# Kernel optimization log

Measured on AMD Instinct MI355X. Metric: run time of the kernel, lower is better.

## Reference

```python
"""Two layers of a hybrid decoder trunk with Hymba-style parallel head groups.

Each layer (sandwich RMSNorm around both sub-layers):
  h   = RMSNorm_pre(x)
  one combined input projection h @ w_in -> columns partitioned into
     [attn q | attn k | attn v | ret q | ret k | ret v | ret gate]
  group A: sliding-window (128) GQA with learned per-head sinks, partial rotary
           (first quarter of head dims, theta 500000), banded 128-blocks
  group B: multi-scale retention (RetNet), chunkwise recurrent form, own rotary,
           per-head RMSNorm, swish output gate
  concat(group A, group B) @ w_out -> RMSNorm_post -> add to residual
  then gated MLP with causal depthwise conv (width 3) after the up-projection,
  GELU-gated, down-projection, RMSNorm_post, add to residual.

Inputs:  x (BATCH, SEQ, D_MODEL) float32, positions (BATCH, SEQ) int32, per-layer
         stacked weights (leading dim DEPTH).
Output:  (BATCH, SEQ, D_MODEL).
"""
import jax, jax.numpy as jnp
from jax import lax

D_MODEL = 2048
BATCH = 4
SEQ = 4096
DEPTH = 2

D_ATTN = D_MODEL // 2
ATTN_HEAD_DIM = 64
N_Q_HEADS = D_ATTN // ATTN_HEAD_DIM
N_KV_HEADS = 4
WINDOW = 128
BLOCK = 128
ROPE_DIM = ATTN_HEAD_DIM // 4
ROPE_THETA = 500000.0

D_RET = D_MODEL - D_ATTN
RET_HEADS = 4
RET_HEAD_DIM = D_RET // RET_HEADS
RET_CHUNK = 128
RET_THETA = 10000.0

D_KV = N_KV_HEADS * ATTN_HEAD_DIM
D_IN = D_ATTN + 2 * D_KV + 4 * D_RET
D_MIX = D_ATTN + D_RET

D_FF = 5632
CONV_W = 3
EPS = 1e-6
NEG_INF = -1e30


def _rms_norm(x, w):
    xf = x.astype(jnp.float32)
    y = xf * lax.rsqrt(jnp.mean(xf * xf, axis=-1, keepdims=True) + EPS)
    return (y * w.astype(jnp.float32)).astype(x.dtype)


def _rope(x, positions, rot_dim, theta):
    half = rot_dim // 2
    inv = jnp.power(jnp.float32(theta), -jnp.arange(half, dtype=jnp.float32) / half)
    ang = positions.astype(jnp.float32)[..., None] * inv
    cos = jnp.cos(ang)[:, :, None, :].astype(x.dtype)
    sin = jnp.sin(ang)[:, :, None, :].astype(x.dtype)
    x1 = x[..., :half]
    x2 = x[..., half:rot_dim]
    return jnp.concatenate([x1 * cos - x2 * sin, x2 * cos + x1 * sin, x[..., rot_dim:]], axis=-1)


def _swa_sink_attention(q, k, v, sinks):
    B, S, Hq, dh = q.shape
    Hkv = k.shape[2]
    G = Hq // Hkv
    nb = S // BLOCK
    qb = q.reshape(B, nb, BLOCK, Hkv, G, dh)

    def band(t):
        tp = jnp.pad(t, ((0, 0), (BLOCK, 0), (0, 0), (0, 0)))
        tb = tp.reshape(B, nb + 1, BLOCK, Hkv, dh)
        return jnp.concatenate([tb[:, :-1], tb[:, 1:]], axis=2)

    kb = band(k)
    vb = band(v)
    s = jnp.einsum('bnqhgd,bnkhd->bhgnqk', qb, kb).astype(jnp.float32) * (dh ** -0.5)
    qi = jnp.arange(BLOCK)[:, None]
    kj = jnp.arange(2 * BLOCK)[None, :]
    diff = BLOCK + qi - kj
    key_pos = jnp.arange(nb)[:, None, None] * BLOCK + kj[None] - BLOCK
    mask = ((diff >= 0) & (diff < WINDOW))[None] & (key_pos >= 0)
    s = jnp.where(mask, s, NEG_INF)
    sink = sinks.astype(jnp.float32).reshape(Hkv, G)[None, :, :, None, None, None]
    m = jnp.maximum(jnp.max(s, axis=-1, keepdims=True), sink)
    p = jnp.exp(s - m)
    denom = jnp.sum(p, axis=-1, keepdims=True) + jnp.exp(sink - m)
    p = (p / denom).astype(v.dtype)
    o = jnp.einsum('bhgnqk,bnkhd->bnqhgd', p, vb)
    return o.reshape(B, S, Hq * dh)


def _retention(q, k, v):
    B, S, H, d = q.shape
    dv = v.shape[-1]
    nc = S // RET_CHUNK
    q = q.astype(jnp.float32)
    k = k.astype(jnp.float32) * (d ** -0.5)
    v = v.astype(jnp.float32)
    lg = jnp.log(1.0 - jnp.power(2.0, -5.0 - jnp.arange(H, dtype=jnp.float32)))
    idx = jnp.arange(RET_CHUNK, dtype=jnp.float32)
    rel = idx[:, None] - idx[None, :]
    intra = jnp.where(rel >= 0, jnp.exp(lg[:, None, None] * jnp.maximum(rel, 0.0)), 0.0)
    q_dec = jnp.exp(lg[:, None] * (idx + 1.0))[..., None]
    k_dec = jnp.exp(lg[:, None] * (RET_CHUNK - 1.0 - idx))[..., None]
    chunk_dec = jnp.exp(lg * RET_CHUNK)[:, None, None]

    def to_chunks(t):
        return t.reshape(B, nc, RET_CHUNK, H, t.shape[-1]).transpose(1, 0, 3, 2, 4)

    def step(state, xs):
        qc, kc, vc = xs
        inner = jnp.einsum('bhij,bhjd->bhid', jnp.einsum('bhid,bhjd->bhij', qc, kc) * intra, vc)
        cross = jnp.einsum('bhid,bhde->bhie', qc * q_dec, state)
        state = state * chunk_dec + jnp.einsum('bhjd,bhje->bhde', kc * k_dec, vc)
        return state, inner + cross

    state0 = jnp.zeros((B, H, d, dv), jnp.float32)
    _, o = lax.scan(step, state0, (to_chunks(q), to_chunks(k), to_chunks(v)))
    return o.transpose(1, 0, 3, 2, 4).reshape(B, S, H, dv)


def _causal_dwconv(u, w, b):
    S = u.shape[1]
    up = jnp.pad(u, ((0, 0), (CONV_W - 1, 0), (0, 0)))
    y = b.astype(u.dtype)
    for kk in range(CONV_W):
        y = y + up[:, kk:kk + S] * w[kk]
    return y


def setup_inputs(seed: int = 0) -> dict:
    key = jax.random.key(seed)
    ks = jax.random.split(key, 16)
    f32 = jnp.float32
    x = jax.random.normal(ks[0], (BATCH, SEQ, D_MODEL), f32)
    positions = jnp.broadcast_to(jnp.arange(SEQ, dtype=jnp.int32), (BATCH, SEQ))
    w_in = jax.random.normal(ks[1], (DEPTH, D_MODEL, D_IN), f32) * D_MODEL ** -0.5
    w_out = jax.random.normal(ks[2], (DEPTH, D_MIX, D_MODEL), f32) * D_MIX ** -0.5
    w_up = jax.random.normal(ks[3], (DEPTH, D_MODEL, 2 * D_FF), f32) * D_MODEL ** -0.5
    w_down = jax.random.normal(ks[4], (DEPTH, D_FF, D_MODEL), f32) * D_FF ** -0.5
    conv_w = jax.random.normal(ks[5], (DEPTH, CONV_W, 2 * D_FF), f32) * CONV_W ** -0.5
    conv_b = jax.random.normal(ks[6], (DEPTH, 2 * D_FF), f32) * 0.02
    attn_sinks = jax.random.normal(ks[7], (DEPTH, N_Q_HEADS), f32) * 0.5
    def gain(k, shape):
        return 1.0 + 0.02 * jax.random.normal(k, shape, f32)
    pre_mix_norm = gain(ks[8], (DEPTH, D_MODEL))
    post_mix_norm = gain(ks[9], (DEPTH, D_MODEL))
    attn_out_norm = gain(ks[10], (DEPTH, D_ATTN))
    ret_out_norm = gain(ks[11], (DEPTH, RET_HEADS, RET_HEAD_DIM))
    pre_ffn_norm = gain(ks[12], (DEPTH, D_MODEL))
    post_ffn_norm = gain(ks[13], (DEPTH, D_MODEL))
    return {"x": x, "positions": positions, "w_in": w_in, "w_out": w_out,
            "w_up": w_up, "w_down": w_down, "conv_w": conv_w, "conv_b": conv_b,
            "attn_sinks": attn_sinks, "pre_mix_norm": pre_mix_norm,
            "post_mix_norm": post_mix_norm, "attn_out_norm": attn_out_norm,
            "ret_out_norm": ret_out_norm, "pre_ffn_norm": pre_ffn_norm,
            "post_ffn_norm": post_ffn_norm}


def reference(x, positions, w_in, w_out, w_up, w_down, conv_w, conv_b, attn_sinks,
              pre_mix_norm, post_mix_norm, attn_out_norm, ret_out_norm,
              pre_ffn_norm, post_ffn_norm):
    B, S, _ = x.shape
    split_at = [D_ATTN, D_ATTN + D_KV, D_ATTN + 2 * D_KV,
                D_ATTN + 2 * D_KV + D_RET, D_ATTN + 2 * D_KV + 2 * D_RET,
                D_ATTN + 2 * D_KV + 3 * D_RET]
    for l in range(DEPTH):
        h = _rms_norm(x, pre_mix_norm[l])
        proj = h @ w_in[l]
        qa, ka, va, qr, kr, vr, gr = jnp.split(proj, split_at, axis=-1)
        qa = _rope(qa.reshape(B, S, N_Q_HEADS, ATTN_HEAD_DIM), positions, ROPE_DIM, ROPE_THETA)
        ka = _rope(ka.reshape(B, S, N_KV_HEADS, ATTN_HEAD_DIM), positions, ROPE_DIM, ROPE_THETA)
        va = va.reshape(B, S, N_KV_HEADS, ATTN_HEAD_DIM)
        ya = _swa_sink_attention(qa, ka, va, attn_sinks[l])
        ya = _rms_norm(ya, attn_out_norm[l])
        qr = _rope(qr.reshape(B, S, RET_HEADS, RET_HEAD_DIM), positions, RET_HEAD_DIM, RET_THETA)
        kr = _rope(kr.reshape(B, S, RET_HEADS, RET_HEAD_DIM), positions, RET_HEAD_DIM, RET_THETA)
        vr = vr.reshape(B, S, RET_HEADS, RET_HEAD_DIM)
        yr = _rms_norm(_retention(qr, kr, vr), ret_out_norm[l]).astype(x.dtype)
        yr = yr.reshape(B, S, D_RET) * jax.nn.silu(gr)
        mix = jnp.concatenate([ya, yr], axis=-1) @ w_out[l]
        x = x + _rms_norm(mix, post_mix_norm[l])
        h = _rms_norm(x, pre_ffn_norm[l])
        u = _causal_dwconv(h @ w_up[l], conv_w[l], conv_b[l])
        a, g = jnp.split(u, 2, axis=-1)
        f = (jax.nn.gelu(a, approximate=True) * g) @ w_down[l]
        x = x + _rms_norm(f, post_ffn_norm[l])
    return x
```

## Files before the change

kernel.hip:

```cpp
#include <hip/hip_runtime.h>
#include <hip/hip_cooperative_groups.h>
#include <cstdio>
namespace cg = cooperative_groups;

#ifndef MK_SINGLE
#define MK_SINGLE 1
#endif

#ifndef DBG_MASK
#define DBG_MASK 1023
#endif
#define LAS __attribute__((address_space(3)))
#define GAS __attribute__((address_space(1)))
typedef unsigned short bf16_t;
typedef short bf16x8 __attribute__((ext_vector_type(8)));
typedef short s16x4 __attribute__((ext_vector_type(4)));
typedef float f32x4 __attribute__((ext_vector_type(4)));
typedef float f32x16 __attribute__((ext_vector_type(16)));
typedef unsigned u32x4 __attribute__((ext_vector_type(4)));
typedef unsigned u32x2 __attribute__((ext_vector_type(2)));

constexpr int BATCH = 4, SEQ = 4096, DM = 2048, M = BATCH * SEQ, DIN = 5632, DFF = 5632, NUP = 11264, DEPTH = 2;
constexpr int C_QA = 0, C_KA = 1024, C_VA = 1280, C_QR = 1536, C_KR = 2560, C_VR = 3584, C_GR = 4608;
constexpr float EPS = 1e-6f;
// ... 88 lines not shown
        const int Ra = Epi::AROWPERM ? (128 * (R >> 6) + 8 * (R & 15) + ((R >> 4) & 3)) : R;
        voffA[i] = (unsigned)(Ra * K + C) * 2u; voffB[i] = (unsigned)(Rb * K + C) * 2u; }
    const size_t kstep = (size_t)(BK * 2);
    const size_t hstepB = (size_t)HALF * K * 2;
    const size_t hstepA = Epi::AROWPERM ? (size_t)4 * K * 2 : (size_t)HALF * K * 2;
    const size_t tstep = (size_t)BM * K * 2;
    const unsigned ldsw = (unsigned)wid * 1024u;
    const int aoff = lds_byte(wr * 64 + fr, fq * 8), boff = lds_byte(wc * 32 + fr, fq * 8);
#define PG8_SA(b, h) (((b) * 2 + (h)) * HTB)
#define PG8_SB(b, h) ((4 + (b) * 2 + (h)) * HTB)
#define PG8_STAGE(bufoff, gbase, voff) do { _Pragma("unroll") for (int _i = 0; _i < 2; ++_i) \
        __builtin_amdgcn_global_load_lds((const unsigned*)((const char*)(gbase) + (voff)[_i]), (LAS unsigned*)(lds + (bufoff) + ldsw + _i * 8192), 16, 0, 0); } while (0)
#define PG8_LDA(dst, b, h) do { _Pragma("unroll") for (int m = 0; m < 4; ++m) _Pragma("unroll") for (int k = 0; k < 2; ++k) dst[m][k] = *(const LAS bf16x8*)(lds + PG8_SA(b, h) + aoff + m * 2048 + k * 1024); } while (0)
#define PG8_LDB(dst, b, h) do { _Pragma("unroll") for (int n = 0; n < 2; ++n) _Pragma("unroll") for (int k = 0; k < 2; ++k) dst[n][k] = *(const LAS bf16x8*)(lds + PG8_SB(b, h) + boff + n * 2048 + k * 1024); } while (0)
#define PG8_MMA(ai, bj, At, Bt) do { __builtin_amdgcn_s_setprio(1); _Pragma("unroll") for (int m = 0; m < 4; ++m) _Pragma("unroll") for (int n = 0; n < 2; ++n) _Pragma("unroll") for (int k = 0; k < 2; ++k) \
        acc[ai][bj][m][n] = __builtin_amdgcn_mfma_f32_16x16x32_bf16(Bt[n][k], At[m][k], acc[ai][bj][m][n], 0, 0, 0); __builtin_amdgcn_s_setprio(0); } while (0)
#define PG8_WAIT_V(n) asm volatile("s_waitcnt vmcnt(" #n ")" ::: "memory")
#define PG8_WAIT_L(n) asm volatile("s_waitcnt lgkmcnt(" #n ")" ::: "memory")
#define PG8_BAR __builtin_amdgcn_s_barrier()
#define PG8_SCHED __builtin_amdgcn_sched_barrier(0)
    Unit cur, nxt; int ui = 0;
    if (!S.next(0, cur)) return;
    f32x4 acc[2][2][4][2];
#pragma unroll
    for (int a = 0; a < 2; ++a)
#pragma unroll
        for (int b = 0; b < 2; ++b)
#pragma unroll
            for (int m = 0; m < 4; ++m)
#pragma unroll
                for (int n = 0; n < 2; ++n) acc[a][b][m][n] = (f32x4){0.f, 0.f, 0.f, 0.f};
    bf16x8 At[4][2], B0[2][2], B1[2][2];
    const char* cA = (const char*)g.A + (size_t)cur.pm * tstep; const char* cB = (const char*)g.Bt + (size_t)cur.pn * tstep;
    f32x4 pre = E.prefetch(cur, wc, lane);
    if constexpr (SP2) {
        PG8_STAGE(PG8_SB(0, 0), cB, voffB); PG8_STAGE(PG8_SB(0, 1), cB + hstepB, voffB); PG8_STAGE(PG8_SA(0, 0), cA, voffA); PG8_STAGE(PG8_SA(0, 1), cA + hstepA, voffA);
        if (wr == 1) PG8_BAR;
        PG8_WAIT_V(2); PG8_BAR;
        PG8_STAGE(PG8_SB(1, 0), cB + kstep, voffB); PG8_STAGE(PG8_SA(1, 0), cA + kstep, voffA); PG8_STAGE(PG8_SB(1, 1), cB + hstepB + kstep, voffB);
        PG8_WAIT_V(6); PG8_BAR;
    } else {
    PG8_STAGE(PG8_SB(0, 0), cB, voffB); PG8_STAGE(PG8_SA(0, 0), cA, voffA); PG8_STAGE(PG8_SB(0, 1), cB + hstepB, voffB); PG8_STAGE(PG8_SA(0, 1), cA + hstepA, voffA);
    if (wr == 1) PG8_BAR;
    PG8_WAIT_V(4); PG8_BAR;
    PG8_STAGE(PG8_SB(1, 0), cB + kstep, voffB); PG8_STAGE(PG8_SA(1, 0), cA + kstep, voffA); PG8_STAGE(PG8_SB(1, 1), cB + hstepB + kstep, voffB);
    PG8_WAIT_V(6); PG8_BAR;
    }
    for (;;) {
        const bool has_next = S.next(ui + 1, nxt);
        const char* nA = has_next ? (const char*)g.A + (size_t)nxt.pm * tstep : cA; const char* nB = has_next ? (const char*)g.Bt + (size_t)nxt.pn * tstep : cB;
        for (int t = 0; t < nt; t += 2) {
            const bool last = (t == nt - 2);
            const char* a1 = cA + (size_t)(t + 1) * kstep;
            const char* a2 = last ? nA : cA + (size_t)(t + 2) * kstep; const char* b2 = last ? nB : cB + (size_t)(t + 2) * kstep;
            const char* a3 = a2 + kstep; const char* b3 = b2 + kstep;
            if constexpr (SP2) {
            PG8_LDB(B0, 0, 0); PG8_LDB(B1, 0, 1); PG8_SCHED; PG8_LDA(At, 0, 0); PG8_STAGE(PG8_SA(1, 1), a1 + hstepA, voffA);
            PG8_WAIT_V(8); PG8_WAIT_L(0); PG8_BAR; PG8_MMA(0, 0, At, B0); PG8_MMA(0, 1, At, B1); PG8_BAR; PG8_SCHED;
            PG8_LDA(At, 0, 1); PG8_STAGE(PG8_SB(0, 0), b2, voffB); PG8_STAGE(PG8_SB(0, 1), b2 + hstepB, voffB); PG8_STAGE(PG8_SA(0, 0), a2, voffA);
            PG8_WAIT_V(8); PG8_WAIT_L(0); PG8_BAR; PG8_MMA(1, 0, At, B0); PG8_MMA(1, 1, At, B1); PG8_BAR; PG8_SCHED;
            PG8_LDB(B0, 1, 0); PG8_LDB(B1, 1, 1); PG8_SCHED; PG8_LDA(At, 1, 0); PG8_STAGE(PG8_SA(0, 1), a2 + hstepA, voffA);
            PG8_WAIT_V(8); PG8_WAIT_L(0); PG8_BAR; PG8_MMA(0, 0, At, B0); PG8_MMA(0, 1, At, B1); PG8_BAR; PG8_SCHED;
            PG8_LDA(At, 1, 1); PG8_STAGE(PG8_SB(1, 0), b3, voffB); PG8_STAGE(PG8_SB(1, 1), b3 + hstepB, voffB); PG8_STAGE(PG8_SA(1, 0), a3, voffA);
            PG8_WAIT_V(8); PG8_WAIT_L(0); PG8_BAR; PG8_MMA(1, 0, At, B0); PG8_MMA(1, 1, At, B1); PG8_BAR; PG8_SCHED;
            } else {
            PG8_LDB(B0, 0, 0); PG8_SCHED; PG8_LDA(At, 0, 0); PG8_STAGE(PG8_SA(1, 1), a1 + hstepA, voffA);
            PG8_WAIT_L(8); PG8_BAR; PG8_WAIT_L(0); PG8_MMA(0, 0, At, B0); PG8_BAR; PG8_SCHED;
            PG8_LDB(B1, 0, 1); PG8_STAGE(PG8_SB(0, 0), b2, voffB);
            PG8_BAR; PG8_WAIT_L(0); PG8_MMA(0, 1, At, B1); PG8_BAR;
            PG8_LDA(At, 0, 1); PG8_STAGE(PG8_SA(0, 0), a2, voffA);
            PG8_BAR; PG8_WAIT_L(0); PG8_MMA(1, 0, At, B0); PG8_BAR; PG8_SCHED;
            PG8_STAGE(PG8_SB(0, 1), b2 + hstepB, voffB);
            PG8_WAIT_V(6); PG8_BAR; PG8_MMA(1, 1, At, B1); PG8_BAR;
            PG8_LDB(B0, 1, 0); PG8_SCHED; PG8_LDA(At, 1, 0); PG8_STAGE(PG8_SA(0, 1), a2 + hstepA, voffA);
            PG8_WAIT_L(8); PG8_BAR; PG8_WAIT_L(0); PG8_MMA(0, 0, At, B0); PG8_BAR; PG8_SCHED;
            PG8_LDB(B1, 1, 1); PG8_STAGE(PG8_SB(1, 0), b3, voffB);
            PG8_BAR; PG8_WAIT_L(0); PG8_MMA(0, 1, At, B1); PG8_BAR;
            PG8_LDA(At, 1, 1); PG8_STAGE(PG8_SA(1, 0), a3, voffA);
            PG8_BAR; PG8_WAIT_L(0); PG8_MMA(1, 0, At, B0); PG8_BAR; PG8_SCHED;
            PG8_STAGE(PG8_SB(1, 1), b3 + hstepB, voffB);
            PG8_WAIT_V(6); PG8_BAR; PG8_MMA(1, 1, At, B1); PG8_BAR;
            }
        }
        if constexpr (ALIGN_EPI) { if (wr == 0) PG8_BAR; }
        E(acc, cur, wr, wc, fr, fq, pre, lds);
        if (!has_next) break;
        pre = E.prefetch(nxt, wc, lane);
#pragma unroll
        for (int a = 0; a < 2; ++a)
#pragma unroll
            for (int b = 0; b < 2; ++b)
#pragma unroll
                for (int m = 0; m < 4; ++m)
#pragma unroll
                    for (int n = 0; n < 2; ++n) acc[a][b][m][n] = (f32x4){0.f, 0.f, 0.f, 0.f};
        cur = nxt; cA = nA; cB = nB; ++ui;
        if constexpr (ALIGN_EPI) { if (wr == 1) PG8_BAR; }
    }
    PG8_WAIT_V(0);
    if constexpr (!ALIGN_EPI) { if (wr == 0) PG8_BAR; }
    PG8_BAR;
#undef PG8_SA
#undef PG8_SB
#undef PG8_STAGE
#undef PG8_LDA
#undef PG8_LDB
#undef PG8_MMA
#undef PG8_WAIT_V
#undef PG8_WAIT_L
#undef PG8_BAR
#undef PG8_SCHED
}

struct EpiF32 {
    static constexpr bool PERM = false, AROWPERM = false;
    float* C; int ldc;
    __device__ __forceinline__ f32x4 prefetch(const Unit&, int, int) const { return (f32x4){0.f, 0.f, 0.f, 0.f}; }
    __device__ __forceinline__ void operator()(const f32x4 (&acc)[2][2][4][2], const Unit& u, int wr, int wc, int fr, int fq, const f32x4&, LAS unsigned char*) const {
        const int row0 = u.pm * BM + wr * 64 + fr, col0 = u.pn * BM + wc * 32 + 4 * fq;
#pragma unroll
        for (int ai = 0; ai < 2; ++ai)
#pragma unroll
            for (int m = 0; m < 4; ++m) { float* rowp = C + (size_t)(row0 + ai * HALF + m * 16) * ldc + col0;
#pragma unroll
                for (int bj = 0; bj < 2; ++bj)
#pragma unroll
                    for (int n = 0; n < 2; ++n) *(f32x4*)(rowp + bj * HALF + n * 16) = acc[ai][bj][m][n]; }
    }
};

struct EpiBf16 {
    static constexpr bool PERM = true, AROWPERM = false;
    bf16_t* O; int ldc;
    __device__ __forceinline__ f32x4 prefetch(const Unit&, int, int) const { return (f32x4){0.f, 0.f, 0.f, 0.f}; }
    __device__ __forceinline__ void operator()(const f32x4 (&acc)[2][2][4][2], const Unit& u, int wr, int wc, int fr, int fq, const f32x4&, LAS unsigned char*) const {
        const int row0 = u.pm * BM + wr * 64 + fr, col0 = u.pn * BM + wc * 32 + 8 * fq;
#pragma unroll
        for (int ai = 0; ai < 2; ++ai)
#pragma unroll
            for (int m = 0; m < 4; ++m) { bf16_t* rowp = O + (size_t)(row0 + ai * HALF + m * 16) * ldc + col0;
#pragma unroll
                for (int bj = 0; bj < 2; ++bj) { const f32x4 v0 = acc[ai][bj][m][0], v1 = acc[ai][bj][m][1];
                    u32x4 w; w.x = pk_bf16(v0[0], v0[1]); w.y = pk_bf16(v0[2], v0[3]); w.z = pk_bf16(v1[0], v1[1]); w.w = pk_bf16(v1[2], v1[3]);
                    *(u32x4*)(rowp + bj * HALF) = w; } }
    }
};

struct EpiProj {
    static constexpr bool PERM = true, AROWPERM = false;
    bf16_t* O; const float* ropeA; const float* ropeR;
    __device__ __forceinline__ f32x4 prefetch(const Unit&, int, int) const { return (f32x4){0.f, 0.f, 0.f, 0.f}; }
    __device__ __forceinline__ void operator()(f32x4 (&acc)[2][2][4][2], const Unit& u, int wr, int wc, int fr, int fq, const f32x4&, LAS unsigned char*) const {
        const int pn = u.pn;
        const int rbase = u.pm * BM + wr * 64 + fr;
        const int cbase = pn * BM + wc * 32 + 8 * fq;
        if (pn <= 4) {
            const float sc = pn < 4 ? 0.125f : 1.0f;
            const bool ropew = (wc & 1) == 0;
#pragma unroll
            for (int ai = 0; ai < 2; ++ai)
#pragma unroll
                for (int m = 0; m < 4; ++m) {
                    const int row = rbase + ai * HALF + m * 16;
                    if (ropew) {
                        const f32x4* tp = (const f32x4*)(ropeA + (size_t)row * 16);
                        const f32x4 cs[2] = {tp[0], tp[1]}; const f32x4 sn[2] = {tp[2], tp[3]};
#pragma unroll
                        for (int bj = 0; bj < 2; ++bj)
#pragma unroll
                            for (int n = 0; n < 2; ++n)
#pragma unroll
                                for (int j = 0; j < 4; ++j) {
                                    const float own = acc[ai][bj][m][n][j]; const float par = __shfl_xor(own, 16);
                                    const float c = cs[n][j], s = sn[n][j];
                                    const float r0 = own * c - par * s, r1 = own * c + par * s;
                                    acc[ai][bj][m][n][j] = (fq == 0) ? r0 : ((fq == 1) ? r1 : own);
                                }
                    }
#pragma unroll
                    for (int bj = 0; bj < 2; ++bj) {
                        const f32x4 v0 = acc[ai][bj][m][0] * sc, v1 = acc[ai][bj][m][1] * sc;
                        u32x4 w; w.x = pk_bf16(v0[0], v0[1]); w.y = pk_bf16(v0[2], v0[3]); w.z = pk_bf16(v1[0], v1[1]); w.w = pk_bf16(v1[2], v1[3]);
                        *(u32x4*)(O + (size_t)row * DIN + cbase + bj * HALF) = w;
                    }
                }
// ... 18 lines not shown
                        acc[ai][1][m][n] = (x2 * cs[n] + x1 * sn[n]) * dec;
                    }
#pragma unroll
                    for (int bj = 0; bj < 2; ++bj) {
                        const f32x4 v0 = acc[ai][bj][m][0], v1 = acc[ai][bj][m][1];
                        u32x4 w; w.x = pk_bf16(v0[0], v0[1]); w.y = pk_bf16(v0[2], v0[3]); w.z = pk_bf16(v1[0], v1[1]); w.w = pk_bf16(v1[2], v1[3]);
                        *(u32x4*)(O + (size_t)row * DIN + cbase + bj * HALF) = w;
                    }
                }
        } else {
            const bool gate = pn >= 18;
#pragma unroll
            for (int ai = 0; ai < 2; ++ai)
#pragma unroll
                for (int m = 0; m < 4; ++m) {
                    const int row = rbase + ai * HALF + m * 16;
#pragma unroll
                    for (int bj = 0; bj < 2; ++bj) {
                        f32x4 v0 = acc[ai][bj][m][0], v1 = acc[ai][bj][m][1];
                        if (gate) {
#pragma unroll
                            for (int j = 0; j < 4; ++j) { v0[j] = silu_f(v0[j]); v1[j] = silu_f(v1[j]); }
                        }
                        u32x4 w; w.x = pk_bf16(v0[0], v0[1]); w.y = pk_bf16(v0[2], v0[3]); w.z = pk_bf16(v1[0], v1[1]); w.w = pk_bf16(v1[2], v1[3]);
                        *(u32x4*)(O + (size_t)row * DIN + cbase + bj * HALF) = w;
                    }
                }
        }
    }
};

struct EpiUpConv {
    static constexpr bool PERM = true, AROWPERM = true;
    bf16_t* ACT; float* EDGE; const float* cw; const float* cb;
    __device__ __forceinline__ f32x4 prefetch(const Unit& u, int wc, int lane) const {
        const int k = lane >> 4, part = (lane >> 3) & 1, c = 4 * (lane & 7);
        const float* p = (k < 3 ? cw + (size_t)k * NUP : cb) + part * DFF + u.pn * 128 + wc * 32 + c;
        return *(const f32x4*)p;
    }
    __device__ __forceinline__ void operator()(const f32x4 (&acc)[2][2][4][2], const Unit& u, int wr, int wc, int fr, int fq, const f32x4& pre, LAS unsigned char* lds) const {
        const int lane = fq * 16 + fr;
        LAS float* wl = (LAS float*)(lds + STAGE_BYTES + (wr * 4 + wc) * 1024);
        *(LAS f32x4*)(wl + 4 * lane) = pre;
        const int rowh = u.pm * BM + wr * HALF;
        const int hidx = rowh >> 7;
#pragma unroll
        for (int n = 0; n < 2; ++n) {
            const int ca = u.pn * 128 + wc * 32 + 8 * fq + 4 * n;
            const LAS float* wq = wl + 8 * fq + 4 * n;
            const f32x4 wa0 = *(const LAS f32x4*)(wq), wa1 = *(const LAS f32x4*)(wq + 64), wa2 = *(const LAS f32x4*)(wq + 128), ba = *(const LAS f32x4*)(wq + 192);
            const f32x4 wg0 = *(const LAS f32x4*)(wq + 32), wg1 = *(const LAS f32x4*)(wq + 96), wg2 = *(const LAS f32x4*)(wq + 160), bg = *(const LAS f32x4*)(wq + 224);
            const f32x4 a6 = acc[1][0][2][n], a7 = acc[1][0][3][n], g6 = acc[1][1][2][n], g7 = acc[1][1][3][n];
            f32x4 pa6, pa7, pg6, pg7;
#pragma unroll
            for (int j = 0; j < 4; ++j) { pa6[j] = dpp_ror<0x121>(a6[j]); pa7[j] = dpp_ror<0x121>(a7[j]); pg6[j] = dpp_ror<0x121>(g6[j]); pg7[j] = dpp_ror<0x121>(g7[j]); }
#pragma unroll
            for (int gi = 0; gi < 8; ++gi) {
                const f32x4 a = acc[gi >> 2][0][gi & 3][n], g = acc[gi >> 2][1][gi & 3][n];
                const f32x4 am1 = gi >= 1 ? acc[(gi - 1 + 8) % 8 >> 2][0][(gi - 1 + 8) % 8 & 3][n] : pa7;
                const f32x4 gm1 = gi >= 1 ? acc[(gi - 1 + 8) % 8 >> 2][1][(gi - 1 + 8) % 8 & 3][n] : pg7;
                const f32x4 am2 = gi >= 2 ? acc[(gi - 2 + 8) % 8 >> 2][0][(gi - 2 + 8) % 8 & 3][n] : (gi == 1 ? pa7 : pa6);
                const f32x4 gm2 = gi >= 2 ? acc[(gi - 2 + 8) % 8 >> 2][1][(gi - 2 + 8) % 8 & 3][n] : (gi == 1 ? pg7 : pg6);
                const f32x4 ua = wa0 * am2 + wa1 * am1 + wa2 * a + ba;
                const f32x4 ug = wg0 * gm2 + wg1 * gm1 + wg2 * g + bg;
                const int row = rowh + 8 * fr + gi;
                if (!(gi < 2 && fr == 0)) {
                    u32x2 w; w.x = pk_bf16(gelu_tanh(ua[0]) * ug[0], gelu_tanh(ua[1]) * ug[1]); w.y = pk_bf16(gelu_tanh(ua[2]) * ug[2], gelu_tanh(ua[3]) * ug[3]);
                    *(u32x2*)(ACT + (size_t)row * DFF + ca) = w;
                }
                if (gi < 2 && fr == 0) { float* e = EDGE + (size_t)(hidx * 4 + gi) * NUP; *(f32x4*)(e + ca) = a; *(f32x4*)(e + DFF + ca) = g; }
                if (gi >= 6 && fr == 15) { float* e = EDGE + (size_t)(hidx * 4 + gi - 4) * NUP; *(f32x4*)(e + ca) = a; *(f32x4*)(e + DFF + ca) = g; }
            }
        }
    }
};
}

typedef const Args __attribute__((address_space(4)))* KArgs;
struct Frame {
    LAS unsigned char* lds;
    int tid, lane, wave, G, bid;
    KArgs ka;
    GAS unsigned char* ws;
};
#define WSP(T, off) ((T*)(F.ws + (off)))
#define P_WinT  WSP(bf16_t, WS_WIN)
#define P_WoutT WSP(bf16_t, WS_WOUT)
#define P_WupT  WSP(bf16_t, WS_WUP)
#define P_WdnT  WSP(bf16_t, WS_WDN)
#define P_XN    WSP(bf16_t, WS_XN)
#define P_PROJ  WSP(bf16_t, WS_BIG)
#define P_ACT   WSP(bf16_t, WS_BIG)
#define P_MIX   WSP(float, WS_BIG)
#define P_MIXB  WSP(bf16_t, WS_BIG)
#define P_MIX2B WSP(bf16_t, WS_MIXIN)
#define P_MIXIN WSP(bf16_t, WS_MIXIN)
#define P_MIX2  WSP(float, WS_MIXIN)
#define P_YARAW WSP(bf16_t, WS_YARAW)
#define P_STATE WSP(bf16_t, WS_STATE)
#define P_ROPEA WSP(float, WS_ROPEA)
#define P_ROPER WSP(float, WS_ROPER)
#define P_EDGE  WSP(float, WS_EDGE)
#define P_XR    WSP(bf16_t, WS_XR)

__device__ __forceinline__ void transpose_item(const float* W, int K, int N, bf16_t* WT, int k0, int n0, int drow0, LAS float* scr, int lane) {
#pragma unroll 8
    for (int i = 0; i < 64; ++i) scr[i * 65 + lane] = W[(size_t)(k0 + i) * N + n0 + lane];
    asm volatile("s_waitcnt lgkmcnt(0)" ::: "memory");
    const int c = lane & 7;
#pragma unroll
    for (int j = 0; j < 8; ++j) { const int n = (lane >> 3) + 8 * j; const LAS float* s = scr + (8 * c) * 65 + n;
        u32x4 o; o.x = pk_bf16(s[0 * 65], s[1 * 65]); o.y = pk_bf16(s[2 * 65], s[3 * 65]); o.z = pk_bf16(s[4 * 65], s[5 * 65]); o.w = pk_bf16(s[6 * 65], s[7 * 65]);
        *(u32x4*)(WT + (size_t)(drow0 + n) * K + k0 + 8 * c) = o; }
    asm volatile("s_waitcnt lgkmcnt(0)" ::: "memory");
}
__device__ __forceinline__ void p0_prologue(Frame& F) {
    LAS float* scr = (LAS float*)(F.lds + F.wave * 16640);
    const int gw = F.bid * NWAVES + F.wave, NGW = F.G * NWAVES;
    constexpr int I_IN = (DM / 64) * (DIN / 64), I_OUT = (DM / 64) * (DM / 64), I_UP = (DM / 64) * (NUP / 64), I_DN = (DFF / 64) * (DM / 64);
    constexpr int PER_L = I_IN + I_OUT + I_UP + I_DN;
    for (int it = gw; it < DEPTH * PER_L; it += NGW) {
        const int l = it / PER_L; int r = it % PER_L;
        if (r < I_IN) { const int nb = DIN / 64, kb = r / nb, n0 = 64 * (r % nb); transpose_item(((const float*)(GAS const float*)F.ka->w_in) + (size_t)l * DM * DIN, DM, DIN, P_WinT + (size_t)l * DIN * DM, 64 * kb, n0, n0, scr, F.lane); continue; } r -= I_IN;
        if (r < I_OUT) { const int nb = DM / 64, kb = r / nb, n0 = 64 * (r % nb); transpose_item(((const float*)(GAS const float*)F.ka->w_out) + (size_t)l * DM * DM, DM, DM, P_WoutT + (size_t)l * DM * DM, 64 * kb, n0, n0, scr, F.lane); continue; } r -= I_OUT;
        if (r < I_UP) { const int nb = NUP / 64, kb = r / nb, n0 = 64 * (r % nb);
            const int bj = n0 >= DFF ? 1 : 0, cc = n0 - bj * DFF, drow = 256 * (cc >> 7) + 128 * bj + (cc & 127);
            transpose_item(((const float*)(GAS const float*)F.ka->w_up) + (size_t)l * DM * NUP, DM, NUP, P_WupT + (size_t)l * NUP * DM, 64 * kb, n0, drow, scr, F.lane); continue; } r -= I_UP;
        { const int nb = DM / 64, kb = r / nb, n0 = 64 * (r % nb); transpose_item(((const float*)(GAS const float*)F.ka->w_down) + (size_t)l * DFF * DM, DFF, DM, P_WdnT + (size_t)l * DM * DFF, 64 * kb, n0, n0, scr, F.lane); }
    }
    const int gt = F.bid * NTHREADS + F.tid, NGT = F.G * NTHREADS;
    for (int i = gt; i < M * 8; i += NGT) { const int m = i >> 3, f = i & 7;
        const float inv = powf(500000.0f, -(float)f / 8.0f);
        const double rev = (double)((const int*)(GAS const int*)F.ka->pos)[m] * (double)inv * 0.15915494309189535; const float fr = (float)(rev - floor(rev));
        P_ROPEA[(size_t)m * 16 + f] = __builtin_amdgcn_cosf(fr); P_ROPEA[(size_t)m * 16 + 8 + f] = __builtin_amdgcn_sinf(fr); }
    for (int i = gt; i < M * 128; i += NGT) { const int m = i >> 7, f = i & 127;
        const float inv = powf(10000.0f, -(float)f / 128.0f);
        const double rev = (double)((const int*)(GAS const int*)F.ka->pos)[m] * (double)inv * 0.15915494309189535; const float fr = (float)(rev - floor(rev));
        P_ROPER[(size_t)m * 256 + f] = __builtin_amdgcn_cosf(fr); P_ROPER[(size_t)m * 256 + 128 + f] = __builtin_amdgcn_sinf(fr); }
    for (int m = gw; m < M; m += NGW) {
        const f32x4* xr = (const f32x4*)(((const float*)(GAS const float*)F.ka->x) + (size_t)m * DM) + F.lane; f32x4 v[8]; float ss = 0.f;
#pragma unroll
        for (int j = 0; j < 8; ++j) { v[j] = xr[64 * j]; ss += (v[j].x * v[j].x + v[j].y * v[j].y) + (v[j].z * v[j].z + v[j].w * v[j].w); }
        const float rs = rsqrtf(wave_sum(ss) * (1.0f / DM) + EPS);
        u32x2* o = (u32x2*)(P_XN + (size_t)m * DM) + F.lane; const f32x4* wn = (const f32x4*)((const float*)(GAS const float*)F.ka->pre_mix) + F.lane;
#pragma unroll
        for (int j = 0; j < 8; ++j) { const f32x4 w = wn[64 * j]; u32x2 p; p.x = pk_bf16(v[j].x * rs * w.x, v[j].y * rs * w.y); p.y = pk_bf16(v[j].z * rs * w.z, v[j].w * rs * w.w); o[64 * j] = p; }
    }
}

template <bool XI_F32, bool XO_F32>
__device__ __forceinline__ void rowpass(Frame& F, const void* xi_, const bf16_t* mix, const float* wpost, const float* wnext, void* xo_, bool do_xn) {
    const int gw = F.bid * NWAVES + F.wave, NGW = F.G * NWAVES;
    u32x4 mv[4]; f32x4 xv[4][2];
    auto ldx = [&](int m, int j, f32x4& a, f32x4& b2) {
        const int c8 = 8 * (F.lane + 64 * j);
        if (XI_F32) { const float* p = (const float*)xi_ + (size_t)m * DM + c8; a = __builtin_nontemporal_load((const f32x4*)p); b2 = __builtin_nontemporal_load((const f32x4*)(p + 4)); }
        else { const u32x4 r = __builtin_nontemporal_load((const u32x4*)((const bf16_t*)xi_ + (size_t)m * DM + c8));
               a = (f32x4){bf_lo(r.x), bf_hi(r.x), bf_lo(r.y), bf_hi(r.y)}; b2 = (f32x4){bf_lo(r.z), bf_hi(r.z), bf_lo(r.w), bf_hi(r.w)}; }
    };
    f32x4 wpv[4][2], wnv[4][2];
#pragma unroll
    for (int j = 0; j < 4; ++j) { const int c8 = 8 * (F.lane + 64 * j); wpv[j][0] = *(const f32x4*)(wpost + c8); wpv[j][1] = *(const f32x4*)(wpost + c8 + 4); wnv[j][0] = *(const f32x4*)(wnext + c8); wnv[j][1] = *(const f32x4*)(wnext + c8 + 4); }
    int m = gw;
    if (m < M) {
#pragma unroll
        for (int j = 0; j < 4; ++j) { mv[j] = __builtin_nontemporal_load((const u32x4*)(mix + (size_t)m * DM + 8 * (F.lane + 64 * j))); ldx(m, j, xv[j][0], xv[j][1]); }
    }
    while (m < M) {
        const int mn = m + NGW;
        u32x4 nmv[4]; f32x4 nxv[4][2];
        if (mn < M) {
#pragma unroll
            for (int j = 0; j < 4; ++j) { nmv[j] = __builtin_nontemporal_load((const u32x4*)(mix + (size_t)mn * DM + 8 * (F.lane + 64 * j))); ldx(mn, j, nxv[j][0], nxv[j][1]); }
        } else {
#pragma unroll
            for (int j = 0; j < 4; ++j) { nmv[j] = mv[j]; nxv[j][0] = xv[j][0]; nxv[j][1] = xv[j][1]; }
        }
        f32x4 v[4][2]; float ss = 0.f;
#pragma unroll
        for (int j = 0; j < 4; ++j) {
            v[j][0] = (f32x4){bf_lo(mv[j].x), bf_hi(mv[j].x), bf_lo(mv[j].y), bf_hi(mv[j].y)}; v[j][1] = (f32x4){bf_lo(mv[j].z), bf_hi(mv[j].z), bf_lo(mv[j].w), bf_hi(mv[j].w)};
#pragma unroll
            for (int q = 0; q < 2; ++q) ss += (v[j][q].x * v[j][q].x + v[j][q].y * v[j][q].y) + (v[j][q].z * v[j][q].z + v[j][q].w * v[j][q].w);
        }
        const float rs = rsqrtf(wave_sum(ss) * (1.0f / DM) + EPS);
        float s2 = 0.f;
#pragma unroll
        for (int j = 0; j < 4; ++j) { const int c8 = 8 * (F.lane + 64 * j);
#pragma unroll
            for (int q = 0; q < 2; ++q) { const f32x4 y = xv[j][q] + v[j][q] * rs * wpv[j][q]; v[j][q] = y;
                s2 += (y.x * y.x + y.y * y.y) + (y.z * y.z + y.w * y.w); }
            if (XO_F32) { float* p = (float*)xo_ + (size_t)m * DM + c8; __builtin_nontemporal_store(v[j][0], (f32x4*)p); __builtin_nontemporal_store(v[j][1], (f32x4*)(p + 4)); }
            else { u32x4 p; p.x = pk_bf16(v[j][0].x, v[j][0].y); p.y = pk_bf16(v[j][0].z, v[j][0].w); p.z = pk_bf16(v[j][1].x, v[j][1].y); p.w = pk_bf16(v[j][1].z, v[j][1].w);
                   *(u32x4*)((bf16_t*)xo_ + (size_t)m * DM + c8) = p; }
        }
        if (do_xn) {
            const float rs2 = rsqrtf(wave_sum(s2) * (1.0f / DM) + EPS);
#pragma unroll
            for (int j = 0; j < 4; ++j) { const int c8 = 8 * (F.lane + 64 * j); const f32x4 w0 = wnv[j][0], w1 = wnv[j][1];
                u32x4 p; p.x = pk_bf16(v[j][0].x * rs2 * w0.x, v[j][0].y * rs2 * w0.y); p.y = pk_bf16(v[j][0].z * rs2 * w0.z, v[j][0].w * rs2 * w0.w);
                p.z = pk_bf16(v[j][1].x * rs2 * w1.x, v[j][1].y * rs2 * w1.y); p.w = pk_bf16(v[j][1].z * rs2 * w1.z, v[j][1].w * rs2 * w1.w);
                *(u32x4*)(P_XN + (size_t)m * DM + c8) = p; }
        }
#pragma unroll
        for (int j = 0; j < 4; ++j) { mv[j] = nmv[j]; xv[j][0] = nxv[j][0]; xv[j][1] = nxv[j][1]; }
        m = mn;
    }
}

typedef short v4i16_t __attribute__((ext_vector_type(4)));
__device__ __forceinline__ s16x4 vtr(const LAS unsigned char* p) { return __builtin_bit_cast(s16x4, __builtin_amdgcn_ds_read_tr16_b64_v4i16((LAS v4i16_t*)p)); }
__device__ __forceinline__ bf16x8 vtr8(const LAS unsigned char* lo, const LAS unsigned char* hi) { const s16x4 a = vtr(lo), b = vtr(hi); return __builtin_shufflevector(a, b, 0, 1, 2, 3, 4, 5, 6, 7); }

constexpr int AT_KPB = 144, AT_VPB = 192;
constexpr int AT_V_OFF = 256 * AT_KPB;
__device__ __forceinline__ void attn_load(Frame& F, int unit, u32x4 (&kv)[4], u32x4 (&vv)[4]) {
    const int b = unit >> 7, nb = (unit >> 2) & 31, kvh = unit & 3;
    const int tokc = b * SEQ + nb * 128;
#pragma unroll
    for (int i = 0; i < 4; ++i) {
        const int p = F.tid + NTHREADS * i, row = p >> 3, ch = p & 7;
        const bool valid = (nb > 0) || (row >= 128);
        kv[i] = (u32x4){0u, 0u, 0u, 0u}; vv[i] = (u32x4){0u, 0u, 0u, 0u};
        if (valid) { const bf16_t* src = P_PROJ + (size_t)(tokc - 128 + row) * DIN + 64 * kvh + 8 * ch; kv[i] = *(const u32x4*)(src + C_KA); vv[i] = *(const u32x4*)(src + C_VA); }
    }
}
__device__ __forceinline__ void attn_qload(Frame& F, int unit, int pp, int lane, bf16x8 (&Q)[4]) {
    const int b = unit >> 7, nb = (unit >> 2) & 31, kvh = unit & 3, pass = F.wave + 8 * pp, g = pass >> 2, c = pass & 3, hq = 4 * kvh + g;
    const bf16_t* qp = P_PROJ + (size_t)(b * SEQ + nb * 128 + 32 * c + (lane & 31)) * DIN + C_QA + 64 * hq + 8 * (lane >> 5);
// ... 368 lines not shown

    if (threadIdx.x < 16) ((LAS unsigned*)(F.lds + LDS_BARW_OFF))[threadIdx.x] = 0u;
    __syncthreads();
    const XcdBarrier xbar = xcd_barrier_post((unsigned*)(GAS unsigned*)F.ka->ws, (volatile LAS unsigned*)(F.lds + LDS_BARW_OFF));
    const int ph_hi = F.ka->ph_hi;
    for (int ph = F.ka->ph_lo; ph < ph_hi; ++ph) {
        { int t_ = threadIdx.x; asm volatile("" : "+v"(t_)); F.tid = t_; F.lane = t_ & 63; F.wave = __builtin_amdgcn_readfirstlane(t_ >> 6);
          int b_ = blockIdx.x; asm volatile("" : "+s"(b_)); F.bid = b_; int g_ = gridDim.x; asm volatile("" : "+s"(g_)); F.G = g_;
          unsigned long long w_ = (unsigned long long)F.ka->ws; asm volatile("" : "+s"(w_)); F.ws = (GAS unsigned char*)w_;
          unsigned l_ = (unsigned)(size_t)lds_raw; asm volatile("" : "+s"(l_)); F.lds = (LAS unsigned char*)(size_t)l_; }
        if (ph == 0) {
            if (DBG_MASK & 1) p0_prologue(F);
        } else {
            const int l = (ph - 1) / 9, sp = (ph - 1) % 9;
            if (sp == 0 && (DBG_MASK & 2)) {
                pg8::Gemm g{P_XN, P_WinT + (size_t)l * DIN * DM, M, DIN, DM}; pg8::StaticOrder S; S.init(M, DIN, F.G, F.bid);
                pg8::EpiProj E{P_PROJ, P_ROPEA, P_ROPER};
                pg8::gemm_phase<pg8::EpiProj>(F.lds, g, S, E, F.tid);
            } else if (sp == 1 && (DBG_MASK & 4)) {
                if (F.G >= 256) {
                    if (F.bid < 128) ret_scan_task(F, F.bid);
                    else attn_units(F, l, F.bid - 128, F.G - 128);
                } else {
                    for (int t = F.bid; t < 128 + 512; t += F.G) { if (t < 128) ret_scan_task(F, t); else attn_units(F, l, t - 128, 512); }
                }
            } else if (sp == 2 && (DBG_MASK & 8)) {
                for (int t = F.bid; t < 512; t += F.G) ret_out_task(F, l, t);
                attn_norm_rows(F, l);
            } else if (sp == 3 && (DBG_MASK & 16)) {
                pg8::Gemm g{P_MIXIN, P_WoutT + (size_t)l * DM * DM, M, DM, DM}; pg8::StaticOrder S; S.init(M, DM, F.G, F.bid);
                pg8::EpiBf16 E{P_MIXB, DM};
                pg8::gemm_phase<pg8::EpiBf16>(F.lds, g, S, E, F.tid);
            } else if (sp == 4 && (DBG_MASK & 32)) {
                if (l == 0) rowpass<true, false>(F, ((const float*)(GAS const float*)F.ka->x), P_MIXB, ((const float*)(GAS const float*)F.ka->post_mix), ((const float*)(GAS const float*)F.ka->pre_ffn), P_XR, true);
                else rowpass<false, false>(F, P_XR, P_MIXB, ((const float*)(GAS const float*)F.ka->post_mix) + (size_t)l * DM, ((const float*)(GAS const float*)F.ka->pre_ffn) + (size_t)l * DM, P_XR, true);
            } else if (sp == 5 && (DBG_MASK & 64)) {
                pg8::Gemm g{P_XN, P_WupT + (size_t)l * NUP * DM, M, NUP, DM}; pg8::StaticOrder S; S.init(M, NUP, F.G, F.bid);
                pg8::EpiUpConv E{P_ACT, P_EDGE, ((const float*)(GAS const float*)F.ka->conv_w) + (size_t)l * 3 * NUP, ((const float*)(GAS const float*)F.ka->conv_b) + (size_t)l * NUP};
                pg8::gemm_phase<pg8::EpiUpConv>(F.lds, g, S, E, F.tid);
            } else if (sp == 6 && (DBG_MASK & 128)) {
                conv_fixup(F, l);
            } else if (sp == 7 && (DBG_MASK & 256)) {
                pg8::Gemm g{P_ACT, P_WdnT + (size_t)l * DM * DFF, M, DM, DFF}; pg8::StaticOrder S; S.init(M, DM, F.G, F.bid);
                pg8::EpiBf16 E{P_MIX2B, DM};
                pg8::gemm_phase<pg8::EpiBf16>(F.lds, g, S, E, F.tid);
            } else if (sp == 8 && (DBG_MASK & 512)) {
                if (l + 1 < DEPTH) rowpass<false, false>(F, P_XR, P_MIX2B, ((const float*)(GAS const float*)F.ka->post_ffn) + (size_t)l * DM, ((const float*)(GAS const float*)F.ka->pre_mix) + (size_t)(l + 1) * DM, P_XR, true);
                else rowpass<false, true>(F, P_XR, P_MIX2B, ((const float*)(GAS const float*)F.ka->post_ffn) + (size_t)l * DM, ((const float*)(GAS const float*)F.ka->pre_mix), ((float*)(GAS float*)F.ka->out), false);
            }
        }
        if (ph + 1 < ph_hi) {
            if (ph_hi > NPHASES) { __syncthreads(); cg::this_grid().sync(); }
            else xcd_barrier(xbar);
        }
    }
}

extern "C" void kernel_launch(void* const* d_in, const int* in_sizes, int n_in, void* d_out, int out_size, void* d_ws, size_t ws_size, hipStream_t stream) {
    static int grid = 0;
    if (grid == 0) {
        if (n_in != 15 || in_sizes[0] != M * DM || out_size != M * DM || ws_size < WS_END) {
            fprintf(stderr, "kernel_launch: unexpected shapes (n_in %d, in0 %d, out %d, ws %zu < %zu)\n", n_in, n_in > 0 ? in_sizes[0] : -1, out_size, ws_size, (size_t)WS_END); grid = -1; return; }
        int dev = 0, cus = 0, per_cu = 0;
        hipGetDevice(&dev); hipDeviceGetAttribute(&cus, hipDeviceAttributeMultiprocessorCount, dev);
        hipFuncSetAttribute((const void*)fwd_kernel, hipFuncAttributeMaxDynamicSharedMemorySize, LDS_BYTES);
        hipOccupancyMaxActiveBlocksPerMultiprocessor(&per_cu, (const void*)fwd_kernel, NTHREADS, LDS_BYTES);
        if (per_cu < 1) per_cu = 1;
        (void)hipGetLastError();
        grid = cus * per_cu;
        if (grid > 256) grid = 256;
    }
    if (grid < 0) return;
    Args a{};
    a.x = (const float*)d_in[0]; a.pos = (const int*)d_in[1]; a.w_in = (const float*)d_in[2]; a.w_out = (const float*)d_in[3]; a.w_up = (const float*)d_in[4];
    a.w_down = (const float*)d_in[5]; a.conv_w = (const float*)d_in[6]; a.conv_b = (const float*)d_in[7]; a.sinks = (const float*)d_in[8];
    a.pre_mix = (const float*)d_in[9]; a.post_mix = (const float*)d_in[10]; a.attn_norm = (const float*)d_in[11]; a.ret_norm = (const float*)d_in[12];
    a.pre_ffn = (const float*)d_in[13]; a.post_ffn = (const float*)d_in[14];
    a.out = (float*)d_out; a.ws = (unsigned char*)d_ws;
#if MK_SINGLE
    hipMemsetAsync(d_ws, 0, 16384, stream);
    a.ph_lo = 0; a.ph_hi = NPHASES;
// ... 8 lines not shown
```

Baseline: 3.596 ms.

## Fold pre-FFN RMSNorm gain into w_up and apply row scale in GEMM epilogue

The pre-FFN RMSNorm gain is now multiplied into the transposed up-projection weights during weight preparation. The residual rowpass stores only a per-row rsqrt scale instead of writing a normalized bf16 copy. The up-projection GEMM reads the residual stream directly and scales its accumulators by the row scale in the epilogue. This removes one full M×D bf16 write and its later read, at the cost of extra epilogue loads and multiplies, and slightly different rounding because the unnormalized residual is what gets cast to bf16.

```diff
diff --git a/kernel.hip b/kernel.hip
--- a/kernel.hip
+++ b/kernel.hip
@@ -144,7 +144,7 @@
                 for (int n = 0; n < 2; ++n) acc[a][b][m][n] = (f32x4){0.f, 0.f, 0.f, 0.f};
     bf16x8 At[4][2], B0[2][2], B1[2][2];
     const char* cA = (const char*)g.A + (size_t)cur.pm * tstep; const char* cB = (const char*)g.Bt + (size_t)cur.pn * tstep;
-    f32x4 pre = E.prefetch(cur, wc, lane);
+    typename Epi::Pre pre = E.prefetch(cur, wr, wc, lane);
     if constexpr (SP2) {
         PG8_STAGE(PG8_SB(0, 0), cB, voffB); PG8_STAGE(PG8_SB(0, 1), cB + hstepB, voffB); PG8_STAGE(PG8_SA(0, 0), cA, voffA); PG8_STAGE(PG8_SA(0, 1), cA + hstepA, voffA);
         if (wr == 1) PG8_BAR;
@@ -197,7 +197,7 @@
         if constexpr (ALIGN_EPI) { if (wr == 0) PG8_BAR; }
         E(acc, cur, wr, wc, fr, fq, pre, lds);
         if (!has_next) break;
-        pre = E.prefetch(nxt, wc, lane);
+        pre = E.prefetch(nxt, wr, wc, lane);
 #pragma unroll
         for (int a = 0; a < 2; ++a)
 #pragma unroll
@@ -227,8 +227,9 @@
 struct EpiF32 {
     static constexpr bool PERM = false, AROWPERM = false;
     float* C; int ldc;
-    __device__ __forceinline__ f32x4 prefetch(const Unit&, int, int) const { return (f32x4){0.f, 0.f, 0.f, 0.f}; }
-    __device__ __forceinline__ void operator()(const f32x4 (&acc)[2][2][4][2], const Unit& u, int wr, int wc, int fr, int fq, const f32x4&, LAS unsigned char*) const {
+    struct Pre {};
+    __device__ __forceinline__ Pre prefetch(const Unit&, int, int, int) const { return Pre{}; }
+    __device__ __forceinline__ void operator()(const f32x4 (&acc)[2][2][4][2], const Unit& u, int wr, int wc, int fr, int fq, const Pre&, LAS unsigned char*) const {
         const int row0 = u.pm * BM + wr * 64 + fr, col0 = u.pn * BM + wc * 32 + 4 * fq;
 #pragma unroll
         for (int ai = 0; ai < 2; ++ai)
@@ -244,8 +245,9 @@
 struct EpiBf16 {
     static constexpr bool PERM = true, AROWPERM = false;
     bf16_t* O; int ldc;
-    __device__ __forceinline__ f32x4 prefetch(const Unit&, int, int) const { return (f32x4){0.f, 0.f, 0.f, 0.f}; }
-    __device__ __forceinline__ void operator()(const f32x4 (&acc)[2][2][4][2], const Unit& u, int wr, int wc, int fr, int fq, const f32x4&, LAS unsigned char*) const {
+    struct Pre {};
+    __device__ __forceinline__ Pre prefetch(const Unit&, int, int, int) const { return Pre{}; }
+    __device__ __forceinline__ void operator()(const f32x4 (&acc)[2][2][4][2], const Unit& u, int wr, int wc, int fr, int fq, const Pre&, LAS unsigned char*) const {
         const int row0 = u.pm * BM + wr * 64 + fr, col0 = u.pn * BM + wc * 32 + 8 * fq;
 #pragma unroll
         for (int ai = 0; ai < 2; ++ai)
@@ -261,8 +263,9 @@
 struct EpiProj {
     static constexpr bool PERM = true, AROWPERM = false;
     bf16_t* O; const float* ropeA; const float* ropeR;
-    __device__ __forceinline__ f32x4 prefetch(const Unit&, int, int) const { return (f32x4){0.f, 0.f, 0.f, 0.f}; }
-    __device__ __forceinline__ void operator()(f32x4 (&acc)[2][2][4][2], const Unit& u, int wr, int wc, int fr, int fq, const f32x4&, LAS unsigned char*) const {
+    struct Pre {};
+    __device__ __forceinline__ Pre prefetch(const Unit&, int, int, int) const { return Pre{}; }
+    __device__ __forceinline__ void operator()(f32x4 (&acc)[2][2][4][2], const Unit& u, int wr, int wc, int fr, int fq, const Pre&, LAS unsigned char*) const {
         const int pn = u.pn;
         const int rbase = u.pm * BM + wr * 64 + fr;
         const int cbase = pn * BM + wc * 32 + 8 * fq;
@@ -347,16 +350,24 @@
 
 struct EpiUpConv {
     static constexpr bool PERM = true, AROWPERM = true;
-    bf16_t* ACT; float* EDGE; const float* cw; const float* cb;
-    __device__ __forceinline__ f32x4 prefetch(const Unit& u, int wc, int lane) const {
+    bf16_t* ACT; float* EDGE; const float* cw; const float* cb; const float* RS;
+    struct Pre { f32x4 c, r0, r1; };
+    __device__ __forceinline__ Pre prefetch(const Unit& u, int wr, int wc, int lane) const {
         const int k = lane >> 4, part = (lane >> 3) & 1, c = 4 * (lane & 7);
         const float* p = (k < 3 ? cw + (size_t)k * NUP : cb) + part * DFF + u.pn * 128 + wc * 32 + c;
-        return *(const f32x4*)p;
-    }
-    __device__ __forceinline__ void operator()(const f32x4 (&acc)[2][2][4][2], const Unit& u, int wr, int wc, int fr, int fq, const f32x4& pre, LAS unsigned char* lds) const {
+        const float* r = RS + u.pm * BM + wr * HALF + 8 * (lane & 15);
+        Pre P; P.c = *(const f32x4*)p; P.r0 = *(const f32x4*)r; P.r1 = *(const f32x4*)(r + 4); return P;
+    }
+    __device__ __forceinline__ void operator()(f32x4 (&acc)[2][2][4][2], const Unit& u, int wr, int wc, int fr, int fq, const Pre& pre, LAS unsigned char* lds) const {
         const int lane = fq * 16 + fr;
         LAS float* wl = (LAS float*)(lds + STAGE_BYTES + (wr * 4 + wc) * 1024);
-        *(LAS f32x4*)(wl + 4 * lane) = pre;
+        *(LAS f32x4*)(wl + 4 * lane) = pre.c;
+#pragma unroll
+        for (int gi = 0; gi < 8; ++gi) { const float rsv = gi < 4 ? pre.r0[gi & 3] : pre.r1[gi & 3];
+#pragma unroll
+            for (int bj = 0; bj < 2; ++bj)
+#pragma unroll
+                for (int n = 0; n < 2; ++n) acc[gi >> 2][bj][gi & 3][n] *= rsv; }
         const int rowh = u.pm * BM + wr * HALF;
         const int hidx = rowh >> 7;
 #pragma unroll
@@ -404,6 +415,7 @@
 #define P_WupT  WSP(bf16_t, WS_WUP)
 #define P_WdnT  WSP(bf16_t, WS_WDN)
 #define P_XN    WSP(bf16_t, WS_XN)
+#define P_RS    WSP(float, 65536)
 #define P_PROJ  WSP(bf16_t, WS_BIG)
 #define P_ACT   WSP(bf16_t, WS_BIG)
 #define P_MIX   WSP(float, WS_BIG)
@@ -418,9 +430,10 @@
 #define P_EDGE  WSP(float, WS_EDGE)
 #define P_XR    WSP(bf16_t, WS_XR)
 
-__device__ __forceinline__ void transpose_item(const float* W, int K, int N, bf16_t* WT, int k0, int n0, int drow0, LAS float* scr, int lane) {
+__device__ __forceinline__ void transpose_item(const float* W, int K, int N, bf16_t* WT, int k0, int n0, int drow0, LAS float* scr, int lane, const float* gain = nullptr) {
+    const float gl = gain ? gain[k0 + lane] : 1.0f;
 #pragma unroll 8
-    for (int i = 0; i < 64; ++i) scr[i * 65 + lane] = W[(size_t)(k0 + i) * N + n0 + lane];
+    for (int i = 0; i < 64; ++i) scr[i * 65 + lane] = W[(size_t)(k0 + i) * N + n0 + lane] * __builtin_bit_cast(float, __builtin_amdgcn_readlane(__builtin_bit_cast(int, gl), i));
     asm volatile("s_waitcnt lgkmcnt(0)" ::: "memory");
     const int c = lane & 7;
 #pragma unroll
@@ -440,7 +453,7 @@
         if (r < I_OUT) { const int nb = DM / 64, kb = r / nb, n0 = 64 * (r % nb); transpose_item(((const float*)(GAS const float*)F.ka->w_out) + (size_t)l * DM * DM, DM, DM, P_WoutT + (size_t)l * DM * DM, 64 * kb, n0, n0, scr, F.lane); continue; } r -= I_OUT;
         if (r < I_UP) { const int nb = NUP / 64, kb = r / nb, n0 = 64 * (r % nb);
             const int bj = n0 >= DFF ? 1 : 0, cc = n0 - bj * DFF, drow = 256 * (cc >> 7) + 128 * bj + (cc & 127);
-            transpose_item(((const float*)(GAS const float*)F.ka->w_up) + (size_t)l * DM * NUP, DM, NUP, P_WupT + (size_t)l * NUP * DM, 64 * kb, n0, drow, scr, F.lane); continue; } r -= I_UP;
+            transpose_item(((const float*)(GAS const float*)F.ka->w_up) + (size_t)l * DM * NUP, DM, NUP, P_WupT + (size_t)l * NUP * DM, 64 * kb, n0, drow, scr, F.lane, ((const float*)(GAS const float*)F.ka->pre_ffn) + (size_t)l * DM); continue; } r -= I_UP;
         { const int nb = DM / 64, kb = r / nb, n0 = 64 * (r % nb); transpose_item(((const float*)(GAS const float*)F.ka->w_down) + (size_t)l * DFF * DM, DFF, DM, P_WdnT + (size_t)l * DM * DFF, 64 * kb, n0, n0, scr, F.lane); }
     }
     const int gt = F.bid * NTHREADS + F.tid, NGT = F.G * NTHREADS;
@@ -464,7 +477,7 @@
 }
 
 template <bool XI_F32, bool XO_F32>
-__device__ __forceinline__ void rowpass(Frame& F, const void* xi_, const bf16_t* mix, const float* wpost, const float* wnext, void* xo_, bool do_xn) {
+__device__ __forceinline__ void rowpass(Frame& F, const void* xi_, const bf16_t* mix, const float* wpost, const float* wnext, void* xo_, int do_xn) {
     const int gw = F.bid * NWAVES + F.wave, NGW = F.G * NWAVES;
     u32x4 mv[4]; f32x4 xv[4][2];
     auto ldx = [&](int m, int j, f32x4& a, f32x4& b2) {
@@ -509,7 +522,8 @@
             else { u32x4 p; p.x = pk_bf16(v[j][0].x, v[j][0].y); p.y = pk_bf16(v[j][0].z, v[j][0].w); p.z = pk_bf16(v[j][1].x, v[j][1].y); p.w = pk_bf16(v[j][1].z, v[j][1].w);
                    *(u32x4*)((bf16_t*)xo_ + (size_t)m * DM + c8) = p; }
         }
-        if (do_xn) {
+        if (do_xn == 2) { const float rs2 = rsqrtf(wave_sum(s2) * (1.0f / DM) + EPS); if (F.lane == 0) P_RS[m] = rs2; }
+        if (do_xn == 1) {
             const float rs2 = rsqrtf(wave_sum(s2) * (1.0f / DM) + EPS);
 #pragma unroll
             for (int j = 0; j < 4; ++j) { const int c8 = 8 * (F.lane + 64 * j); const f32x4 w0 = wnv[j][0], w1 = wnv[j][1];
@@ -944,11 +958,11 @@
                 pg8::EpiBf16 E{P_MIXB, DM};
                 pg8::gemm_phase<pg8::EpiBf16>(F.lds, g, S, E, F.tid);
             } else if (sp == 4 && (DBG_MASK & 32)) {
-                if (l == 0) rowpass<true, false>(F, ((const float*)(GAS const float*)F.ka->x), P_MIXB, ((const float*)(GAS const float*)F.ka->post_mix), ((const float*)(GAS const float*)F.ka->pre_ffn), P_XR, true);
-                else rowpass<false, false>(F, P_XR, P_MIXB, ((const float*)(GAS const float*)F.ka->post_mix) + (size_t)l * DM, ((const float*)(GAS const float*)F.ka->pre_ffn) + (size_t)l * DM, P_XR, true);
+                if (l == 0) rowpass<true, false>(F, ((const float*)(GAS const float*)F.ka->x), P_MIXB, ((const float*)(GAS const float*)F.ka->post_mix), ((const float*)(GAS const float*)F.ka->pre_ffn), P_XR, 2);
+                else rowpass<false, false>(F, P_XR, P_MIXB, ((const float*)(GAS const float*)F.ka->post_mix) + (size_t)l * DM, ((const float*)(GAS const float*)F.ka->pre_ffn) + (size_t)l * DM, P_XR, 2);
             } else if (sp == 5 && (DBG_MASK & 64)) {
-                pg8::Gemm g{P_XN, P_WupT + (size_t)l * NUP * DM, M, NUP, DM}; pg8::StaticOrder S; S.init(M, NUP, F.G, F.bid);
-                pg8::EpiUpConv E{P_ACT, P_EDGE, ((const float*)(GAS const float*)F.ka->conv_w) + (size_t)l * 3 * NUP, ((const float*)(GAS const float*)F.ka->conv_b) + (size_t)l * NUP};
+                pg8::Gemm g{P_XR, P_WupT + (size_t)l * NUP * DM, M, NUP, DM};   pg8::StaticOrder S; S.init(M, NUP, F.G, F.bid);
+                pg8::EpiUpConv E{P_ACT, P_EDGE, ((const float*)(GAS const float*)F.ka->conv_w) + (size_t)l * 3 * NUP, ((const float*)(GAS const float*)F.ka->conv_b) + (size_t)l * NUP, P_RS};
                 pg8::gemm_phase<pg8::EpiUpConv>(F.lds, g, S, E, F.tid);
             } else if (sp == 6 && (DBG_MASK & 128)) {
                 conv_fixup(F, l);
@@ -957,8 +971,8 @@
                 pg8::EpiBf16 E{P_MIX2B, DM};
                 pg8::gemm_phase<pg8::EpiBf16>(F.lds, g, S, E, F.tid);
             } else if (sp == 8 && (DBG_MASK & 512)) {
-                if (l + 1 < DEPTH) rowpass<false, false>(F, P_XR, P_MIX2B, ((const float*)(GAS const float*)F.ka->post_ffn) + (size_t)l * DM, ((const float*)(GAS const float*)F.ka->pre_mix) + (size_t)(l + 1) * DM, P_XR, true);
-                else rowpass<false, true>(F, P_XR, P_MIX2B, ((const float*)(GAS const float*)F.ka->post_ffn) + (size_t)l * DM, ((const float*)(GAS const float*)F.ka->pre_mix), ((float*)(GAS float*)F.ka->out), false);
+                if (l + 1 < DEPTH) rowpass<false, false>(F, P_XR, P_MIX2B, ((const float*)(GAS const float*)F.ka->post_ffn) + (size_t)l * DM, ((const float*)(GAS const float*)F.ka->pre_mix) + (size_t)(l + 1) * DM, P_XR, 1);
+                else rowpass<false, true>(F, P_XR, P_MIX2B, ((const float*)(GAS const float*)F.ka->post_ffn) + (size_t)l * DM, ((const float*)(GAS const float*)F.ka->pre_mix), ((float*)(GAS float*)F.ka->out), 0);
             }
         }
         if (ph + 1 < ph_hi) {
```

Result: no change. 3.579 ms (-0.5%).
